# Kernel tuning notes

Hardware: AMD Instinct MI355X
Metric: run time of the kernel (lower is better)

## Reference

```python
import math
import jax, jax.numpy as jnp
from jax import lax
import numpy as np

D_MODEL = 1024
BATCH = 16
SEQ = 4096
DEPTH = 2
DEC_BATCH = 1
DEC_SEQ = 16384

HEAD_DIM = 64
H_NA = 4
H_DIL = 6
H_GDN = 6
W_NA = H_NA * HEAD_DIM
W_DIL = H_DIL * HEAD_DIM
W_GDN = H_GDN * HEAD_DIM
GRID_W = 64
NA_KH = 8
NA_KW = 16
NA_QB = 16
NA_BAND = 32
DIL_PATTERN = ((128, 1), (512, 4), (2048, 16))
DIL_HPG = H_DIL // len(DIL_PATTERN)
BAND_Q = 64
ROPE_THETA = 10000.0
GDN_CHUNK = 64
CONV_K = 5
N_EXPERTS = 16
D_EXPERT = 2048
EC_FACTOR = 2
N_BRANCH = 3
D_IN = 3 * W_NA + 3 * W_DIL + 4 * W_GDN + 4 * H_GDN + N_BRANCH * D_MODEL
DN_ALPHA = (2 * DEPTH) ** 0.25
DN_BETA = (8 * DEPTH) ** -0.25
LN_EPS = 1e-5
NORM_EPS = 1e-6


def layer_norm(x, g, b):
    xf = x.astype(jnp.float32)
    mu = jnp.mean(xf, axis=-1, keepdims=True)
    var = jnp.mean(jnp.square(xf - mu), axis=-1, keepdims=True)
    return ((xf - mu) * lax.rsqrt(var + LN_EPS) * g + b).astype(x.dtype)


def rope(x, pos):
    half = x.shape[-1] // 2
    inv = ROPE_THETA ** (-jnp.arange(half, dtype=jnp.float32) / half)
    ang = pos.astype(jnp.float32)[:, None] * inv[None, :]
    cos, sin = jnp.cos(ang)[:, None, :], jnp.sin(ang)[:, None, :]
    x1, x2 = x[..., :half], x[..., half:]
    return jnp.concatenate([x1 * cos - x2 * sin, x1 * sin + x2 * cos], axis=-1)


def neighbourhood_attention(q, k, v, rpb):
    b, s, h, dh = q.shape
    rows = s // GRID_W
    kh = min(NA_KH, rows)
    n_cb = GRID_W // NA_QB
    r = jnp.arange(rows)
    row_idx = jnp.clip(r - kh // 2, 0, rows - kh)[:, None] + jnp.arange(kh)[None, :]
    band_start = jnp.clip(jnp.arange(n_cb) * NA_QB - (NA_BAND - NA_QB) // 2, 0, GRID_W - NA_BAND)
    col_idx = band_start[:, None] + jnp.arange(NA_BAND)[None, :]
    qc = jnp.arange(n_cb)[:, None] * NA_QB + jnp.arange(NA_QB)[None, :]
    win_start = jnp.clip(qc - NA_KW // 2, 0, GRID_W - NA_KW)
    kcol = col_idx[:, None, :]
    col_ok = (kcol >= win_start[:, :, None]) & (kcol < win_start[:, :, None] + NA_KW)
    dr = row_idx - r[:, None] + (NA_KH - 1)
    dc = jnp.clip(kcol - qc[:, :, None], -(NA_KW - 1), NA_KW - 1) + (NA_KW - 1)
    bias = rpb[:, dr[:, None, None, :, None], dc[None, :, :, None, :]]
    qg = q.astype(jnp.float32).reshape(b, rows, n_cb, NA_QB, h, dh) * dh ** -0.5
    kg = k.astype(jnp.float32).reshape(b, rows, GRID_W, h, dh)
    vg = v.astype(jnp.float32).reshape(b, rows, GRID_W, h, dh)
    gi_r, gi_c = row_idx[:, None, :, None], col_idx[None, :, None, :]
    kn = kg[:, gi_r, gi_c]
    vn = vg[:, gi_r, gi_c]
    sc = jnp.einsum('brjqhd,brjiwhd->bhrjqiw', qg, kn) + bias
    sc = jnp.where(col_ok[:, :, None, :], sc, -jnp.inf)
    p = jax.nn.softmax(sc, axis=(-2, -1))
    o = jnp.einsum('bhrjqiw,brjiwhd->brjqhd', p, vn)
    return o.reshape(b, s, h * dh)


def banded_attention(q, k, v, half):
    n, L, h, dh = q.shape
    qb = min(BAND_Q, L)
    nb = -(-L // qb)
    Lp = nb * qb
    width = qb + 2 * half
    qp = jnp.pad(q.astype(jnp.float32), ((0, 0), (0, Lp - L), (0, 0), (0, 0))).reshape(n, nb, qb, h, dh)
    pad_kv = ((0, 0), (half, Lp - L + half), (0, 0), (0, 0))
    kp = jnp.pad(k.astype(jnp.float32), pad_kv)
    vp = jnp.pad(v.astype(jnp.float32), pad_kv)
    starts = jnp.arange(nb) * qb
    kidx = starts[:, None] + jnp.arange(width)[None, :]
    kb = kp[:, kidx]
    vb = vp[:, kidx]
    qpos = starts[:, None] + jnp.arange(qb)[None, :]
    kpos = (kidx - half)[:, None, :]
    valid = (jnp.abs(qpos[:, :, None] - kpos) <= half) & (kpos >= 0) & (kpos < L)
    sc = jnp.einsum('nbqhd,nbkhd->nhbqk', qp, kb) * dh ** -0.5
    sc = jnp.where(valid, sc, -jnp.inf)
    m = jnp.max(sc, axis=-1, keepdims=True)
    p = jnp.exp(sc - m)
    den = jnp.sum(p, axis=-1)
    den_t = jnp.moveaxis(den, 1, -1)
    o = jnp.einsum('nhbqk,nbkhd->nbqhd', p, vb) / den_t[..., None]
    o = o.reshape(n, Lp, h, dh)[:, :L]
    m_t = jnp.moveaxis(m[..., 0], 1, -1).reshape(n, Lp, h)[:, :L]
    return o, m_t, den_t.reshape(n, Lp, h)[:, :L]


def dilated_attention(q, k, v):
    b, s, h, dh = q.shape
    outs, maxes, dens = [], [], []
    for g, (win, dil) in enumerate(DIL_PATTERN):
        lo, hi = g * DIL_HPG, (g + 1) * DIL_HPG
        half = win // (2 * dil)
        L = s // dil

        def to_classes(t):
            t = t[:, :, lo:hi].reshape(b, L, dil, DIL_HPG, dh)
            return jnp.swapaxes(t, 1, 2).reshape(b * dil, L, DIL_HPG, dh)

        def from_classes(t):
            rest = t.shape[2:]
            return jnp.swapaxes(t.reshape(b, dil, L, *rest), 1, 2).reshape(b, s, *rest)

        o, m, den = banded_attention(to_classes(q), to_classes(k), to_classes(v), half)
        outs.append(from_classes(o))
        maxes.append(from_classes(m))
        dens.append(from_classes(den))
    o = jnp.stack(outs)
    m = jnp.stack(maxes)
    den = jnp.stack(dens)
    wgt = den * jnp.exp(m - jnp.max(m, axis=0))
    o = jnp.sum(wgt[..., None] * o, axis=0) / jnp.sum(wgt, axis=0)[..., None]
    return o.reshape(b, s, DIL_HPG * dh)


def centred_depthwise_conv(x, w):
    c = x.shape[-1]
    return lax.conv_general_dilated(x, w[:, None, :].astype(x.dtype), window_strides=(1,),
                                    padding=[(CONV_K // 2, CONV_K // 2)],
                                    dimension_numbers=('NWC', 'WIO', 'NWC'), feature_group_count=c)


def l2_normalize(x):
    return x * lax.rsqrt(jnp.sum(jnp.square(x), axis=-1, keepdims=True) + NORM_EPS)


def gated_delta_chunked(q, k, v, beta, g):
    b, s, h, dk = q.shape
    c = GDN_CHUNK
    n = s // c

    def chunks(t):
        return jnp.moveaxis(t.reshape(b, n, c, h, -1), 3, 1)

    q = chunks(q) * dk ** -0.5
    k = chunks(k)
    v = chunks(v)
    beta = jnp.moveaxis(beta.reshape(b, n, c, h), 3, 1)
    gc = jnp.cumsum(jnp.moveaxis(g.reshape(b, n, c, h), 3, 1), axis=-1)
    incl = jnp.tril(jnp.ones((c, c), bool))
    strict = jnp.tril(jnp.ones((c, c), bool), -1)
    diff = gc[..., :, None] - gc[..., None, :]
    decay = jnp.where(incl, jnp.exp(jnp.where(incl, diff, 0.0)), 0.0)
    kb = k * beta[..., None]
    a_mat = jnp.where(strict, jnp.einsum('bhnid,bhnjd->bhnij', kb, k) * decay, 0.0)
    eye = jnp.eye(c, dtype=a_mat.dtype)
    t_mat = lax.linalg.triangular_solve(a_mat + eye, jnp.broadcast_to(eye, a_mat.shape),
                                        left_side=True, lower=True, unit_diagonal=True)
    w = jnp.einsum('bhnij,bhnjd->bhnid', t_mat, kb * jnp.exp(gc)[..., None])
    u = jnp.einsum('bhnij,bhnjd->bhnid', t_mat, v * beta[..., None])
    intra = jnp.where(incl, jnp.einsum('bhnid,bhnjd->bhnij', q, k) * decay, 0.0)
    q_dec = q * jnp.exp(gc)[..., None]
    k_dec = k * jnp.exp(gc[..., -1:] - gc)[..., None]
    g_last = jnp.exp(gc[..., -1])

    def step(state, inp):
        q_i, k_i, u_i, w_i, intra_i, gl_i = inp
        v_new = u_i - jnp.einsum('bhcd,bhde->bhce', w_i, state)
        o_i = jnp.einsum('bhcd,bhde->bhce', q_i, state) + jnp.einsum('bhij,bhje->bhie', intra_i, v_new)
        state = state * gl_i[..., None, None] + jnp.einsum('bhcd,bhce->bhde', k_i, v_new)
        return state, o_i

    xs = tuple(jnp.moveaxis(t, 2, 0) for t in (q_dec, k_dec, u, w, intra, g_last))
    state0 = jnp.zeros((b, h, dk, v.shape[-1]), q.dtype)
    _, o = lax.scan(step, state0, xs)
    o = jnp.moveaxis(jnp.moveaxis(o, 0, 2), 1, 3)
    return o.reshape(b, s, h, -1)


def gdn_branch(q, k, v, z, b_logit, a_logit, conv_w, a_log, dt_bias, norm_w):
    b, s, _ = q.shape
    qkv = jax.nn.silu(centred_depthwise_conv(jnp.concatenate([q, k, v], axis=-1), conv_w)).astype(jnp.float32)
    q, k, v = jnp.split(qkv, 3, axis=-1)
    q = l2_normalize(q.reshape(b, s, H_GDN, HEAD_DIM))
    k = l2_normalize(k.reshape(b, s, H_GDN, HEAD_DIM))
    v = v.reshape(b, s, H_GDN, HEAD_DIM)
    beta = jax.nn.sigmoid(b_logit.astype(jnp.float32)).reshape(b, s, 2, H_GDN)
    g = -jnp.exp(a_log) * jax.nn.softplus(a_logit.astype(jnp.float32).reshape(b, s, 2, H_GDN) + dt_bias)
    o_fwd = gated_delta_chunked(q, k, v, beta[:, :, 0], g[:, :, 0])
    rev = lambda t: jnp.flip(t, axis=1)
    o_bwd = rev(gated_delta_chunked(rev(q), rev(k), rev(v), rev(beta[:, :, 1]), rev(g[:, :, 1])))
    o = o_fwd + o_bwd
    o = o * lax.rsqrt(jnp.mean(jnp.square(o), axis=-1, keepdims=True) + NORM_EPS) * norm_w
    return o.reshape(b, s, W_GDN) * jax.nn.silu(z.astype(jnp.float32))


def token_mixer(x, w_in, na_rpb, conv_w, a_log, dt_bias, gdn_norm_w, w_br_na, w_br_dil, w_br_gdn, w_out):
    b, s, _ = x.shape
    proj = jnp.einsum('bsd,de->bse', x, w_in)
    sizes = (W_NA,) * 3 + (W_DIL,) * 3 + (W_GDN,) * 4 + (2 * H_GDN, 2 * H_GDN, N_BRANCH * D_MODEL)
    offsets = [int(o) for o in np.cumsum(sizes)[:-1]]
    qa, ka, va, qd, kd, vd, qc, kc, vc, zc, bc, ac, gates = jnp.split(proj, offsets, axis=-1)
    heads = lambda t, h: t.reshape(b, s, h, HEAD_DIM)
    o_na = neighbourhood_attention(heads(qa, H_NA), heads(ka, H_NA), heads(va, H_NA), na_rpb)
    pos = jnp.arange(s)
    o_dil = dilated_attention(rope(heads(qd, H_DIL).astype(jnp.float32), pos),
                              rope(heads(kd, H_DIL).astype(jnp.float32), pos), heads(vd, H_DIL))
    o_gdn = gdn_branch(qc, kc, vc, zc, bc, ac, conv_w, a_log, dt_bias, gdn_norm_w)
    gate = jax.nn.sigmoid(gates.astype(jnp.float32)).reshape(b, s, N_BRANCH, D_MODEL)
    br_na = jnp.einsum('bsw,wd->bsd', o_na.astype(x.dtype), w_br_na)
    br_dil = jnp.einsum('bsw,wd->bsd', o_dil.astype(x.dtype), w_br_dil)
    br_gdn = jnp.einsum('bsw,wd->bsd', o_gdn.astype(x.dtype), w_br_gdn)
    merged = gate[:, :, 0] * br_na + gate[:, :, 1] * br_dil + gate[:, :, 2] * br_gdn
    return jnp.einsum('bsd,de->bse', merged.astype(x.dtype), w_out)


def expert_choice_ffn(x, w_router, w_up, w_gate, w_down):
    b, s, d = x.shape
    n = b * s
    t = x.reshape(n, d)
# ... rest of the reference not shown
```

## Files before the change

kernel.hip:

```cpp
#include <hip/hip_runtime.h>
#include <stdint.h>
#include <stdio.h>

#define LAS __attribute__((address_space(3)))
#define DI __device__ __forceinline__
typedef unsigned short bf16_t;
typedef short bf16x8 __attribute__((ext_vector_type(8)));
typedef float f32x4 __attribute__((ext_vector_type(4)));
typedef float f32x2 __attribute__((ext_vector_type(2)));
typedef float f32x16 __attribute__((ext_vector_type(16)));
typedef unsigned u32x4 __attribute__((ext_vector_type(4)));
typedef unsigned u32x2 __attribute__((ext_vector_type(2)));
typedef __bf16 bf16x2v __attribute__((ext_vector_type(2)));

#ifndef MK_N_LAUNCHES
#define MK_N_LAUNCHES 1
#endif

constexpr int D = 1024, T_ALL = 81920, T_P = 65536, T_S = 16384, SLABMAX = 32768, NSLAB = 3;
constexpr int DIN = 6552, NPROJ = 3584;
constexpr int C_QA = 0, C_KA = 256, C_VA = 512, C_QD = 768, C_KD = 1152, C_VD = 1536, C_QC = 1920, C_KC = 2304, C_VC = 2688, C_ZC = 3072;
constexpr int NE = 16, DE = 2048, CAP_P = 8192, CAP_S = 2048, CAP = CAP_P + CAP_S;
constexpr float ALPHA = 1.41421356237f, LN_EPS = 1e-5f, NORM_EPS = 1e-6f;
constexpr size_t MiB = 1u << 20;
// ... 97 lines not shown
#define PG8_WAIT_L(n) asm volatile("s_waitcnt lgkmcnt(" #n ")" ::: "memory")
#define PG8_BAR __builtin_amdgcn_s_barrier()
#define PG8_SCHED __builtin_amdgcn_sched_barrier(0)
    Unit cur, nxt; int ui = 0;
    if (!S.next(0, cur)) return;
    f32x4 acc[2][2][4][2];
#pragma unroll
    for (int a = 0; a < 2; ++a)
#pragma unroll
        for (int b = 0; b < 2; ++b)
#pragma unroll
            for (int m = 0; m < 4; ++m)
#pragma unroll
                for (int n = 0; n < 2; ++n) acc[a][b][m][n] = (f32x4){0.f, 0.f, 0.f, 0.f};
    typedef int v4i_ __attribute__((ext_vector_type(4))); typedef int v8i_ __attribute__((ext_vector_type(8)));
    bf16x8 At[4][2], B0[2][2], B1[2][2]; v8i_ At8[4], B08[2], B18[2];
    int fp8_unit_scale = 0x7F7F7F7F; asm volatile("" : "+v"(fp8_unit_scale));
    const char* cA = (const char*)g.A + (size_t)cur.pm * tstep; const char* cB = (const char*)g.Bt + (size_t)cur.pn * tstep;
    S.a_ready(cur);
    PG8_STAGE(PG8_SB(0, 0), cB, voffB); PG8_STAGE(PG8_SA(0, 0), cA, voffA); PG8_STAGE(PG8_SB(0, 1), cB + hstep, voffB); PG8_STAGE(PG8_SA(0, 1), cA + hstep, voffA);
    if (wr == 1) PG8_BAR;
    PG8_WAIT_V(4); PG8_BAR;
    PG8_STAGE(PG8_SB(1, 0), cB + kstep, voffB); PG8_STAGE(PG8_SA(1, 0), cA + kstep, voffA); PG8_STAGE(PG8_SB(1, 1), cB + hstep + kstep, voffB);
    PG8_WAIT_V(6); PG8_BAR;
    for (;;) {
        const bool has_next = S.next(ui + 1, nxt);
        const char* nA = has_next ? (const char*)g.A + (size_t)nxt.pm * tstep : cA; const char* nB = has_next ? (const char*)g.Bt + (size_t)nxt.pn * tstep : cB;
        for (int t = 0; t < nt; t += 2) {
            const bool last = (t == nt - 2);
            const char* a1 = cA + (size_t)(t + 1) * kstep;
            const char* a2 = last ? nA : cA + (size_t)(t + 2) * kstep; const char* b2 = last ? nB : cB + (size_t)(t + 2) * kstep;
            const char* a3 = a2 + kstep; const char* b3 = b2 + kstep;
            if (last && has_next) S.a_ready(nxt);
            if constexpr (Epi::SEG) { if (t == 4 || t == 6) { int tz = tid; asm volatile("" : "+v"(tz)); const int wz = __builtin_amdgcn_readfirstlane(tz >> 6), lz = tz & 63; E.mid(acc, cur, t == 4 ? 0 : 1, wz >> 2, wz & 3, lz & 15, lz >> 4); } }
            PG8_LDB(B0, 0, 0); PG8_SCHED; PG8_LDA(At, 0, 0); PG8_STAGE(PG8_SA(1, 1), a1 + hstep, voffA);
            PG8_WAIT_L(8); PG8_BAR; PG8_WAIT_L(0); PG8_MMA(0, 0, At, B0); PG8_BAR; PG8_SCHED;
            PG8_LDB(B1, 0, 1); PG8_STAGE(PG8_SB(0, 0), b2, voffB);
            PG8_BAR; PG8_WAIT_L(0); PG8_MMA(0, 1, At, B1); PG8_BAR;
            PG8_LDA(At, 0, 1); PG8_STAGE(PG8_SA(0, 0), a2, voffA);
            PG8_BAR; PG8_WAIT_L(0); PG8_MMA(1, 0, At, B0); PG8_BAR; PG8_SCHED;
            PG8_STAGE(PG8_SB(0, 1), b2 + hstep, voffB);
            PG8_WAIT_V(6); PG8_BAR; PG8_MMA(1, 1, At, B1); PG8_BAR;
            PG8_LDB(B0, 1, 0); PG8_SCHED; PG8_LDA(At, 1, 0); PG8_STAGE(PG8_SA(0, 1), a2 + hstep, voffA);
            PG8_WAIT_L(8); PG8_BAR; PG8_WAIT_L(0); PG8_MMA(0, 0, At, B0); PG8_BAR; PG8_SCHED;
            PG8_LDB(B1, 1, 1); PG8_STAGE(PG8_SB(1, 0), b3, voffB);
            PG8_BAR; PG8_WAIT_L(0); PG8_MMA(0, 1, At, B1); PG8_BAR;
            PG8_LDA(At, 1, 1); PG8_STAGE(PG8_SA(1, 0), a3, voffA);
            PG8_BAR; PG8_WAIT_L(0); PG8_MMA(1, 0, At, B0); PG8_BAR; PG8_SCHED;
            PG8_STAGE(PG8_SB(1, 1), b3 + hstep, voffB);
            PG8_WAIT_V(6); PG8_BAR; PG8_MMA(1, 1, At, B1); PG8_BAR;
        }
        if constexpr (Epi::FP8) asm volatile("s_nop 15\n\ts_nop 15\n\ts_nop 15" ::: "memory");
        { int tz = tid; asm volatile("" : "+v"(tz)); const int wz = __builtin_amdgcn_readfirstlane(tz >> 6), lz = tz & 63;
          E(acc, cur, wz >> 2, wz & 3, lz & 15, lz >> 4); } S.done(cur);
        if (!has_next) break;
#pragma unroll
        for (int a = 0; a < 2; ++a)
#pragma unroll
            for (int b = 0; b < 2; ++b)
#pragma unroll
                for (int m = 0; m < 4; ++m)
#pragma unroll
                    for (int n = 0; n < 2; ++n) acc[a][b][m][n] = (f32x4){0.f, 0.f, 0.f, 0.f};
        cur = nxt; cA = nA; cB = nB; ++ui;
    }
    PG8_WAIT_V(0);
    if (wr == 0) PG8_BAR;
    PG8_BAR;
#undef PG8_SA
#undef PG8_SB
#undef PG8_STAGE
#undef PG8_LDA
#undef PG8_LD8
#undef PG8_LDB
#undef PG8_MMA
#undef PG8_WAIT_V
#undef PG8_WAIT_L
#undef PG8_BAR
#undef PG8_SCHED
}

struct EpiInProj {
    static constexpr bool PERM = true, SEG = false, FP8 = false;
    bf16_t* O; float* BA;
    __device__ __forceinline__ void operator()(const f32x4 (&acc)[2][2][4][2], const Unit& u, int wr, int wc, int fr, int fq) const {
        const int row0 = u.pm * BM + wr * 64 + fr, col0 = u.pn * BM + wc * 32 + 8 * fq;
        const bool sig = false, ba = (u.pn == 13) && (wc == 0) && (fq < 3);
#pragma unroll
        for (int ai = 0; ai < 2; ++ai)
#pragma unroll
            for (int m = 0; m < 4; ++m) { int row = row0 + ai * HALF + m * 16; asm volatile("" : "+v"(row)); bf16_t* rowp = O + (size_t)row * NPROJ + col0;
#pragma unroll
                for (int bj = 0; bj < 2; ++bj) { f32x4 v0 = acc[ai][bj][m][0], v1 = acc[ai][bj][m][1];
                    if (sig) {
#pragma unroll
                        for (int j = 0; j < 4; ++j) { v0[j] = sigmoidf_(v0[j]); v1[j] = sigmoidf_(v1[j]); } }
                    u32x4 w; w.x = pk2(v0[0], v0[1]); w.y = pk2(v0[2], v0[3]); w.z = pk2(v1[0], v1[1]); w.w = pk2(v1[2], v1[3]);
                    *(u32x4*)(rowp + bj * HALF) = w;
                    if (bj == 1 && ba) { float* bp = BA + (size_t)row * 32 + 8 * fq; *(f32x4*)bp = v0; *(f32x4*)(bp + 4) = v1; } } }
    }
};
struct EpiGates {
    static constexpr bool PERM = true, SEG = false, FP8 = true;
    unsigned char* G;
    static __device__ __forceinline__ unsigned q4(const f32x4& v) { unsigned r = 0u;
#pragma unroll
        for (int j = 0; j < 4; ++j) { const float t = __builtin_amdgcn_exp2f(v[j] * (-0.03125f * 1.44269504088896f));
            r = __builtin_amdgcn_cvt_pk_u8_f32(fmaxf(frcp(__builtin_fmaf(t, 1.0f / 255.0f, 1.0f / 255.0f)), 1.0f), j, r); }
        return r; }
    __device__ __forceinline__ void operator()(const f32x4 (&acc)[2][2][4][2], const Unit& u, int wr, int wc, int fr, int fq) const {
#pragma unroll
        for (int ai = 0; ai < 2; ++ai)
#pragma unroll
            for (int m = 0; m < 4; ++m) {
                unsigned boff = (unsigned)(((u.pm * 12 + u.pn) * (16 * 512) + ((wr * 4 + wc) * 64 + fq * 16 + fr)) * 8 + ((ai * 4 + m) * 2) * 4096); asm volatile("" : "+v"(boff));
#pragma unroll
                for (int bj = 0; bj < 2; ++bj) { u32x2 w; w.x = q4(acc[ai][bj][m][0]); w.y = q4(acc[ai][bj][m][1]);
                    *(u32x2*)(G + (boff + bj * 4096)) = w; }
                asm volatile("" ::: "memory"); }
    }
};
struct EpiGateCat {
    static constexpr bool PERM = true, SEG = true, FP8 = false;
    const u32x2* GT; bf16_t* MB;
    static __device__ __forceinline__ float ub(unsigned x, int j) { return (float)((x >> (8 * j)) & 0xffu); }
    __device__ __forceinline__ void mid(f32x4 (&acc)[2][2][4][2], const Unit& u, int seg, int wr, int wc, int fr, int fq) const {
        {
            int toff = (wr * 4 + wc) * 64 + fq * 16 + fr; asm volatile("" : "+v"(toff));
            const u32x2* ga = GT + ((size_t)u.pm * 12 + seg * 4 + u.pn) * (16 * 512) + toff; const u32x2* gb = ga + (size_t)4 * 16 * 512;
            u32x2 A_[2][4][2], B_[2][4][2];
#pragma unroll
            for (int ai = 0; ai < 2; ++ai)
#pragma unroll
                for (int m = 0; m < 4; ++m)
#pragma unroll
                    for (int bj = 0; bj < 2; ++bj) { A_[ai][m][bj] = ga[((ai * 4 + m) * 2 + bj) * 512]; B_[ai][m][bj] = gb[((ai * 4 + m) * 2 + bj) * 512]; }
#pragma unroll
            for (int ai = 0; ai < 2; ++ai)
#pragma unroll
                for (int m = 0; m < 4; ++m)
#pragma unroll
                    for (int bj = 0; bj < 2; ++bj) { const u32x2 a_ = A_[ai][m][bj], b_ = B_[ai][m][bj]; f32x4& v0 = acc[ai][bj][m][0]; f32x4& v1 = acc[ai][bj][m][1];
#pragma unroll
                        for (int j = 0; j < 4; ++j) { v0[j] *= ub(a_.x, j) * frcp(ub(b_.x, j)); v1[j] *= ub(a_.y, j) * frcp(ub(b_.y, j)); } }
            asm volatile("" ::: "memory"); }
    }
    __device__ __forceinline__ void operator()(const f32x4 (&acc)[2][2][4][2], const Unit& u, int wr, int wc, int fr, int fq) const {
        const int row0 = u.pm * BM + wr * 64 + fr, col0 = u.pn * BM + wc * 32 + 8 * fq;
#pragma unroll
        for (int ai = 0; ai < 2; ++ai) {
            int rowb = row0 + ai * HALF; asm volatile("" : "+v"(rowb)); bf16_t* mp0 = MB + (size_t)rowb * D + col0;
            int toff = (wr * 4 + wc) * 64 + fq * 16 + fr; asm volatile("" : "+v"(toff));
            const u32x2* gc = GT + ((size_t)u.pm * 12 + 8 + u.pn) * (16 * 512) + toff;
            u32x2 gw[4][2];
#pragma unroll
            for (int m = 0; m < 4; ++m)
#pragma unroll
                for (int bj = 0; bj < 2; ++bj) gw[m][bj] = gc[((ai * 4 + m) * 2 + bj) * 512];
#pragma unroll
            for (int m = 0; m < 4; ++m)
#pragma unroll
                for (int bj = 0; bj < 2; ++bj) { const u32x2 g_ = gw[m][bj]; const f32x4 v0 = acc[ai][bj][m][0] * (1.0f / 255.0f), v1 = acc[ai][bj][m][1] * (1.0f / 255.0f); u32x4 w;
                    w.x = pk2(v0[0] * ub(g_.x, 0), v0[1] * ub(g_.x, 1)); w.y = pk2(v0[2] * ub(g_.x, 2), v0[3] * ub(g_.x, 3)); w.z = pk2(v1[0] * ub(g_.y, 0), v1[1] * ub(g_.y, 1)); w.w = pk2(v1[2] * ub(g_.y, 2), v1[3] * ub(g_.y, 3));
                    *(u32x4*)(mp0 + (size_t)(m * 16) * D + bj * HALF) = w; }
            asm volatile("" ::: "memory"); }
    }
};
struct EpiRes {
    static constexpr bool PERM = true, SEG = false, FP8 = false;
    const bf16_t* XR; bf16_t* H;
    __device__ __forceinline__ void operator()(const f32x4 (&acc)[2][2][4][2], const Unit& u, int wr, int wc, int fr, int fq) const {
        const int row0 = u.pm * BM + wr * 64 + fr, col0 = u.pn * BM + wc * 32 + 8 * fq;
#pragma unroll
        for (int ai = 0; ai < 2; ++ai) {
            int rowb = row0 + ai * HALF; asm volatile("" : "+v"(rowb)); const size_t off0 = (size_t)rowb * D + col0;
            u32x4 xr[4][2];
#pragma unroll
            for (int m = 0; m < 4; ++m)
#pragma unroll
                for (int bj = 0; bj < 2; ++bj) xr[m][bj] = *(const u32x4*)(XR + off0 + (size_t)(m * 16) * D + bj * HALF);
#pragma unroll
            for (int m = 0; m < 4; ++m)
#pragma unroll
                for (int bj = 0; bj < 2; ++bj) { const u32x4 x = xr[m][bj]; const f32x4 v0 = acc[ai][bj][m][0], v1 = acc[ai][bj][m][1]; u32x4 w;
                    w.x = pk2(bflo(x.x) * ALPHA + v0[0], bfhi(x.x) * ALPHA + v0[1]); w.y = pk2(bflo(x.y) * ALPHA + v0[2], bfhi(x.y) * ALPHA + v0[3]);
                    w.z = pk2(bflo(x.z) * ALPHA + v1[0], bfhi(x.z) * ALPHA + v1[1]); w.w = pk2(bflo(x.w) * ALPHA + v1[2], bfhi(x.w) * ALPHA + v1[3]);
                    *(u32x4*)(H + off0 + (size_t)(m * 16) * D + bj * HALF) = w; }
            asm volatile("" ::: "memory"); }
    }
};
struct EpiSwiglu {
    static constexpr bool PERM = true, SEG = false, FP8 = true;
    unsigned char* HID;
// ... 64 lines not shown
        if (sum == G) break;
        __builtin_amdgcn_s_sleep(1);
        if ((++sp & 255u) == 0u) { if (xb_ld(&bar[XB_TMO])) break; if (sp > XB_SPIN_CAP) { atomicAdd(&bar[XB_TMO], 1u); break; } }
    }
    nloc = mine > 0u ? mine : 1u; nx = cnt > 0u ? cnt : 1u;
}
__device__ __forceinline__ void xcd_barrier(const XcdBarrier& b) {
    asm volatile("s_waitcnt vmcnt(0)" ::: "memory");
    __syncthreads();
    if (threadIdx.x == 0) {
        unsigned* bar = b.bar; asm volatile("" : "+s"(bar));
        __builtin_amdgcn_s_waitcnt(0);
        unsigned nloc = b.st[0], nx = b.st[1];
        if (nloc == 0u) { xcd_barrier_complete(bar, b.x, nloc, nx); b.st[0] = nloc; b.st[1] = nx; }
        const unsigned old = xb_add(&bar[XB_XSUB(b.x)], 1u);
        const unsigned gen = old / nloc;
        if (old + 1u == (gen + 1u) * nloc) {
            __builtin_amdgcn_fence(__ATOMIC_RELEASE, "agent");
            asm volatile("s_waitcnt vmcnt(0)" ::: "memory");
            const unsigned og = xb_add(&bar[XB_TOP], 1u);
            const unsigned tg = og / nx;
            if (og + 1u == (tg + 1u) * nx) xb_add(&bar[XB_TOPGEN], 1u);
            else XB_SPIN(xb_ld(&bar[XB_TOPGEN]) == tg, bar);
            __builtin_amdgcn_fence(__ATOMIC_ACQUIRE, "agent");
            xb_add(&bar[XB_XGEN(b.x)], 1u);
            asm volatile("s_waitcnt vmcnt(0)" ::: "memory");
        } else {
            XB_SPIN(xb_ld(&bar[XB_XGEN(b.x)]) == gen, bar);
            __builtin_amdgcn_fence(__ATOMIC_ACQUIRE, "agent");
            asm volatile("s_waitcnt vmcnt(0)" ::: "memory");
        }
    }
    __syncthreads();
}

struct Args { const float* in[20]; float* out; unsigned char* ws; int ph_lo, ph_hi; };
typedef const __attribute__((address_space(4))) Args* KArgs;
DI KArgs kargs() { KArgs p = (KArgs)__builtin_amdgcn_kernarg_segment_ptr(); asm volatile("" : "+s"(p)); return p; }
struct Ctx {
    float* out; unsigned char* ws;
    int tid, lane, wave, G, bid;
    int layer, slab;
    int nseq, seqlen;
    int stok, sbase;
    int dry;
};
#define WSP(T, off) ((T*)(c.ws + (off)))
#define BIGP(T, off) ((T*)(c.ws + WS_BIG + (off)))

__device__ const float INV_FREQ[32] = {1.000000000e+00f, 7.498942018e-01f, 5.623413324e-01f, 4.216965139e-01f, 3.162277639e-01f, 2.371373773e-01f, 1.778279394e-01f, 1.333521456e-01f, 1.000000015e-01f, 7.498942316e-02f, 5.623413250e-02f, 4.216964915e-02f, 3.162277490e-02f, 2.371373773e-02f, 1.778279431e-02f, 1.333521400e-02f, 9.999999776e-03f, 7.498942316e-03f, 5.623413250e-03f, 4.216964822e-03f, 3.162277630e-03f, 2.371373819e-03f, 1.778279431e-03f, 1.333521446e-03f, 1.000000047e-03f, 7.498941850e-04f, 5.623413017e-04f, 4.216965172e-04f, 3.162277571e-04f, 2.371373703e-04f, 1.778279402e-04f, 1.333521504e-04f};
DI void tr_item(const float* src, long src_ld, int src_col0, int nvalid, int kvalid, bf16_t* dst, long dst_ld, int dst_row0, int k0, LAS float* scr, int lane) {
    float tv[32];
#pragma unroll
    for (int i = 0; i < 32; ++i) { const int kk = 2 * i + (lane >> 5), cc = lane & 31;
        tv[i] = 0.f; if ((k0 + kk) < kvalid && cc < nvalid) tv[i] = src[(size_t)(k0 + kk) * src_ld + src_col0 + cc]; }
#pragma unroll
    for (int i = 0; i < 32; ++i) { const int kk = 2 * i + (lane >> 5), cc = lane & 31; scr[kk * 33 + cc] = tv[i]; }
    asm volatile("s_waitcnt lgkmcnt(0)" ::: "memory");
    const int c8 = lane & 7;
#pragma unroll
    for (int j = 0; j < 4; ++j) { const int n = (lane >> 3) + 8 * j; const LAS float* s = scr + (8 * c8) * 33 + n;
        u32x4 o; o.x = pk2(s[0 * 33], s[1 * 33]); o.y = pk2(s[2 * 33], s[3 * 33]); o.z = pk2(s[4 * 33], s[5 * 33]); o.w = pk2(s[6 * 33], s[7 * 33]);
        *(u32x4*)(dst + (size_t)(dst_row0 + n) * dst_ld + k0 + 8 * c8) = o; }
    asm volatile("s_waitcnt lgkmcnt(0)" ::: "memory");
}
DI void tr_item8(const float* src, long src_ld, int src_col0, int kvalid, unsigned char* dst, long dst_ld, int dst_row0, int k0, float scale, LAS float* scr, int lane) {
    float tv[32];
#pragma unroll
    for (int i = 0; i < 32; ++i) { const int kk = 2 * i + (lane >> 5), cc = lane & 31; tv[i] = 0.f; if ((k0 + kk) < kvalid) tv[i] = src[(size_t)(k0 + kk) * src_ld + src_col0 + cc]; }
#pragma unroll
    for (int i = 0; i < 32; ++i) { const int kk = 2 * i + (lane >> 5), cc = lane & 31; scr[kk * 33 + cc] = tv[i]; }
    asm volatile("s_waitcnt lgkmcnt(0)" ::: "memory");
    const int c8 = lane & 7;
#pragma unroll
    for (int j = 0; j < 4; ++j) { const int n = (lane >> 3) + 8 * j; const LAS float* s = scr + (8 * c8) * 33 + n;
        u32x2 o; o.x = pk4_fp8(s[0 * 33] * scale, s[1 * 33] * scale, s[2 * 33] * scale, s[3 * 33] * scale); o.y = pk4_fp8(s[4 * 33] * scale, s[5 * 33] * scale, s[6 * 33] * scale, s[7 * 33] * scale);
        *(u32x2*)(dst + (size_t)(dst_row0 + n) * dst_ld + k0 + 8 * c8) = o; }
    asm volatile("s_waitcnt lgkmcnt(0)" ::: "memory");
}
DI void phase_weights(KArgs args, LAS unsigned char* lds, const Ctx& c) {
    const int l = c.layer, lane = c.lane;
    LAS float* scr = (LAS float*)(lds + c.wave * 8448);
    const int gw = c.bid * 8 + c.wave, NGW = c.G * 8;
    constexpr int I_IN = 16 * 112 + 16 * 96, I_NA = 4 * 32, I_DIL = 2 * 32, I_GDN = 6 * 32, I_OUT = 16 * 32, I_GU1 = 16 * 128, I_D1 = 32 * 32;
    constexpr int NITEMS = I_IN + I_NA + I_DIL + I_GDN + I_OUT + 16 * I_GU1 + 16 * I_D1;
    for (int it = gw; it < NITEMS; it += NGW) {
        int r = it;
        const float* src; long sld; int sc0, nv = 32, kv; bf16_t* dst; long dld; int dr0, k0;
        if (r < 16 * 112) { const int kb = r / 112, nb = r % 112, n0 = 32 * nb; src = args->in[2] + (size_t)l * D * DIN; sld = DIN; kv = D;
            sc0 = n0; nv = 3480 - n0; if (nv < 0) { nv = 0; sc0 = 0; } if (nv > 32) nv = 32;
            dst = WSP(bf16_t, WS_WIN); dld = D; dr0 = n0; k0 = 64 * kb; }
        else if (r < I_IN) { const int q = r - 16 * 112, kb = q / 96, nb = q % 96;
            tr_item8(args->in[2] + (size_t)l * D * DIN, DIN, 3480 + 32 * nb, D, WSP(unsigned char, WS_WG8), D, 32 * nb, 64 * kb, 32.0f, scr, lane); continue; }
        else if ((r -= I_IN) < I_NA) { const int kb = r / 32, nb = r % 32; src = args->in[8] + (size_t)l * 256 * D; sld = D; sc0 = 32 * nb; kv = 256; dst = WSP(bf16_t, WS_WBR); dld = 768; dr0 = 32 * nb; k0 = 64 * kb; }
        else if ((r -= I_NA) < I_DIL) { const int kb = r / 32, nb = r % 32; src = args->in[9] + (size_t)l * 128 * D; sld = D; sc0 = 32 * nb; kv = 128; dst = WSP(bf16_t, WS_WBR) + 256; dld = 768; dr0 = 32 * nb; k0 = 64 * kb; }
        else if ((r -= I_DIL) < I_GDN) { const int kb = r / 32, nb = r % 32; src = args->in[10] + (size_t)l * 384 * D; sld = D; sc0 = 32 * nb; kv = 384; dst = WSP(bf16_t, WS_WBR) + 384; dld = 768; dr0 = 32 * nb; k0 = 64 * kb; }
        else if ((r -= I_GDN) < I_OUT) { const int kb = r / 32, nb = r % 32; src = args->in[11] + (size_t)l * D * D; sld = D; sc0 = 32 * nb; kv = D; dst = WSP(bf16_t, WS_WOUT); dld = D; dr0 = 32 * nb; k0 = 64 * kb; }
        else if ((r -= I_OUT) < 16 * I_GU1) { const int e = r / I_GU1, q = r % I_GU1, kb = q / 128, nb = q % 128, n0 = 32 * nb, j = n0 >> 8, rr = n0 & 255;
            tr_item8((rr < 128 ? args->in[16] : args->in[15]) + ((size_t)l * NE + e) * D * DE, DE, 128 * j + (rr & 127), D, WSP(unsigned char, WS_WGU) + (size_t)e * 4096 * D, D, n0, 64 * kb, 32.0f, scr, lane); continue; }
        else { r -= 16 * I_GU1; const int e = r / I_D1, q = r % I_D1, kb = q / 32, nb = q % 32;
            tr_item8(args->in[17] + ((size_t)l * NE + e) * DE * D, D, 32 * nb, DE, WSP(unsigned char, WS_WD) + (size_t)e * D * DE, DE, 32 * nb, 64 * kb, 32.0f, scr, lane); continue; }
        tr_item(src, sld, sc0, nv, kv, dst, dld, dr0, k0, scr, lane);
    }
    if (l == 0) {
        for (int t = gw; t < T_ALL; t += NGW) {
            const float* xr = (t < T_P) ? args->in[0] + (size_t)t * D : args->in[1] + (size_t)(t - T_P) * D;
            bf16_t* o = WSP(bf16_t, WS_XB) + (size_t)t * D;
#pragma unroll
            for (int j = 0; j < 4; ++j) { const f32x4 v = *(const f32x4*)(xr + 4 * lane + 256 * j); u32x2 w; w.x = pk2(v[0], v[1]); w.y = pk2(v[2], v[3]); *(u32x2*)(o + 4 * lane + 256 * j) = w;
                *(unsigned*)(WSP(unsigned char, WS_XB8) + (size_t)t * D + 4 * lane + 256 * j) = pk4_fp8(v[0], v[1], v[2], v[3]); }
        }
        float* cs = WSP(float, WS_CS);
        for (int i = c.bid * 512 + c.tid; i < 16384 * 32; i += c.G * 512) { const int pos = i >> 5, k = i & 31;
            const float inv = INV_FREQ[k];
            const float ang = (float)pos * inv;
            cs[pos * 64 + k] = cosf(ang); cs[pos * 64 + 32 + k] = sinf(ang); }
    }
}

constexpr int TLD = 72, TILEB = 64 * TLD * 2;
DI int tsw(int row) { return ((row >> 4) & 3) << 3; }
template <bool SA = false, bool SB = false> DI f32x16 mm_tile(const LAS bf16_t* A, const LAS bf16_t* Bt, int m0, int n0, int lane) {
    f32x16 acc = zero16(); const int r = lane & 31, hh = lane >> 5; const int sa = SA ? tsw(m0 + r) : 0, sb = SB ? tsw(n0 + r) : 0;
#pragma unroll
    for (int ks = 0; ks < 4; ++ks) { const bf16x8 a = *(const LAS bf16x8*)(A + (m0 + r) * TLD + ((16 * ks + 8 * hh) ^ sa)); const bf16x8 b = *(const LAS bf16x8*)(Bt + (n0 + r) * TLD + ((16 * ks + 8 * hh) ^ sb)); acc = MFMA32(a, b, acc); }
    return acc;
}

constexpr int PI_P0 = 0, PI_P1 = 9216, PI_INTRA = 18432, PI_AM = 27648, PI_TT = 45056, PI_TD0 = 54272, PI_TD1 = 60416, PI_PM = 65024, PI_VEC = 71168, PI_BYTES = 72704;
constexpr int PI_WT = PI_AM, PI_UT = PI_TD0;
struct PrepIn { float bl[2], al[2], cw[2]; };
DI void gdn_prep_loads(KArgs args, const Ctx& c, int pu, PrepIn& in) {
    int tid = c.tid; asm volatile("" : "+v"(tid));
    { const float* cwg = args->in[4] + (size_t)c.layer * 5 * 1152 + 64 * (pu % 6);
#pragma unroll
        for (int k = 0; k < 2; ++k) { int i = tid + 512 * k; i = i < 960 ? i : 959; const int tp = i / 192, r = i % 192; in.cw[k] = cwg[tp * 1152 + (r >> 6) * 384 + (r & 63)]; } }
    const int dir = tid >> 8, tg = tid & 255, head = pu % 6, gch = pu / 6, cps = c.seqlen >> 6, seq = gch / cps, n = gch % cps, ia = tg >> 3, p = tg & 7, tr = ia + 32 * dir;
    const float* BA = BIGP(float, B_BA);
#pragma unroll
    for (int h2 = 0; h2 < 2; ++h2) { const int i = ia + 32 * h2, tokl = dir ? 63 - i : i; const float* bar = BA + (size_t)(seq * c.seqlen + n * 64 + tokl) * 32;
        in.bl[h2] = bar[dir * 6 + head]; in.al[h2] = bar[12 + dir * 6 + head]; }
}
DI void gdn_prep_put_cw(LAS unsigned char* L0, const Ctx& c, const PrepIn& in) {
    int tid = c.tid; asm volatile("" : "+v"(tid)); LAS float* CW = (LAS float*)(L0 + LDS_CW);
    CW[tid] = in.cw[0]; if (tid < 448) CW[tid + 512] = in.cw[1];
}
DI void gdn_prep_pair(KArgs args, LAS unsigned char* L0, const Ctx& c, int pu, PrepIn& in, int pu_next) {
    int tid = c.tid; asm volatile("" : "+v"(tid)); const int lane = tid & 63, wave = __builtin_amdgcn_readfirstlane(tid >> 6), l = c.layer;
    const int dir = wave >> 2, wg = wave & 3, tg = tid & 255, head = pu % 6, gch = pu / 6, inst = (gch * 6 + head) * 2 + dir;
    const int cps = c.seqlen >> 6, seq = gch / cps, n = gch % cps;
    const bf16_t* PROJ = BIGP(bf16_t, B_PROJ); const float* BA = BIGP(float, B_BA);
    unsigned char* G = BIGP(unsigned char, B_GSCR) + (size_t)inst * GSTRIDE;
    LAS unsigned char* L = L0 + dir * PI_BYTES;
    LAS bf16_t* P0 = (LAS bf16_t*)(L + PI_P0); LAS bf16_t* P1 = (LAS bf16_t*)(L + PI_P1); LAS bf16_t* INTRA = (LAS bf16_t*)(L + PI_INTRA);
    LAS float* AM = (LAS float*)(L + PI_AM); LAS bf16_t* TT = (LAS bf16_t*)(L + PI_TT);
    LAS float* TD0 = (LAS float*)(L + PI_TD0); LAS float* TD1 = (LAS float*)(L + PI_TD1); LAS float* PM = (LAS float*)(L + PI_PM);
    LAS float* GV = (LAS float*)(L + PI_VEC); LAS float* BV = GV + 64; LAS float* GC = GV + 128;
    LAS bf16_t* WT = (LAS bf16_t*)(L + PI_WT); LAS bf16_t* UT = (LAS bf16_t*)(L + PI_UT);
    const int ia = tg >> 3, p = tg & 7;
    LAS float* XQ = (LAS float*)(L0 + PI_AM);
    LAS float* XK = (LAS float*)(L0 + PI_TT);
    LAS float* XV = (LAS float*)(L0 + PI_BYTES + PI_AM);
    {   float q1[8], k1[8], v1[8];
#pragma unroll
        for (int j = 0; j < 8; ++j) { q1[j] = 0.f; k1[j] = 0.f; v1[j] = 0.f; }
        const LAS float* cw = (const LAS float*)(L0 + LDS_CW) + 8 * p;
        const int tr = ia + 32 * dir;
        u32x4 rqa[5], rka[5], rva[5];
#pragma unroll
        for (int tp = 0; tp < 5; ++tp) { const int pp = n * 64 + tr + tp - 2, ppc = pp < 0 ? 0 : (pp >= c.seqlen ? c.seqlen - 1 : pp);
            const bf16_t* rp = PROJ + (size_t)(seq * c.seqlen + ppc) * NPROJ + 64 * head + 8 * p;
            rqa[tp] = *(const u32x4*)(rp + C_QC); rka[tp] = *(const u32x4*)(rp + C_KC); rva[tp] = *(const u32x4*)(rp + C_VC); }
#pragma unroll
        for (int tp = 0; tp < 5; ++tp) { const LAS float* w = cw + tp * 192;
            const f32x4 wq0 = *(const LAS f32x4*)w, wq1 = *(const LAS f32x4*)(w + 4), wk0 = *(const LAS f32x4*)(w + 64), wk1 = *(const LAS f32x4*)(w + 68), wv0 = *(const LAS f32x4*)(w + 128), wv1 = *(const LAS f32x4*)(w + 132);
            const int pp = n * 64 + tr + tp - 2; const bool inr = (pp >= 0 && pp < c.seqlen);
// ... 638 lines not shown
            if (cum < kk && kk <= c4) { const int j = kk <= c1 ? 0 : (kk <= c2 ? 1 : (kk <= c3 ? 2 : 3)); const int cb = kk <= c1 ? cum : (kk <= c2 ? c1 : (kk <= c3 ? c2 : c3));
                sh[0] = 2047 - 4 * tid - j; sh[1] = kk - cb; sh[2] = (j == 0 ? c1 : (j == 1 ? c2 : (j == 2 ? c3 : c4))) - cb; } }
        __syncthreads();
        prefix |= ((unsigned)sh[0]) << shift; kk = sh[1]; nbin = sh[2];
        __syncthreads();
    }
    const unsigned thr = prefix;
    int* IDX = WSP(int, WS_IDX) + e * CAP + slot0;
    LAS int* ctr = sh + 8;
    if (tid == 0) ctr[0] = 0;
    __syncthreads();
    const bool ordered = kk < nbin; int tie_run = 0;
    const int lane = tid & 63; const unsigned long long ltm = (1ull << lane) - 1ull;
    for (int it = 0; it < (n >> 11); it += 4) {
        u32x4 x4[4];
#pragma unroll
        for (int k = 0; k < 4; ++k) x4[k] = *(const u32x4*)(v + (it + k) * 2048 + 4 * tid);
#pragma unroll
        for (int k = 0; k < 4; ++k) { const u32x4 x = x4[k];
            int tie_base = 0;
            if (ordered) { const int tiec = (x[0] == thr) + (x[1] == thr) + (x[2] == thr) + (x[3] == thr); int tot; tie_base = tie_run + block_excl_scan(tiec, tmp, tid, tot); tie_run += tot; }
            bool sj[4]; int off[4], tot4 = 0;
#pragma unroll
            for (int j = 0; j < 4; ++j) { bool s_ = x[j] > thr; if (x[j] == thr) { s_ = !ordered || tie_base < kk; ++tie_base; } sj[j] = s_;
                const unsigned long long m = __ballot(s_); off[j] = tot4 + __popcll(m & ltm); tot4 += __popcll(m); }
            int base = 0; if (lane == 0 && tot4 > 0) base = __hip_atomic_fetch_add(ctr, tot4, __ATOMIC_RELAXED, __HIP_MEMORY_SCOPE_WORKGROUP);
            base = __builtin_amdgcn_readfirstlane(base);
#pragma unroll
            for (int j = 0; j < 4; ++j) if (sj[j]) IDX[base + off[j]] = t0 + (it + k) * 2048 + 4 * tid + j; } }
}
DI void phase_gather(KArgs args, LAS unsigned char* L, const Ctx& c) {
    const int lane = c.lane; const int* IDX = WSP(int, WS_IDX); const bf16_t* XB = WSP(bf16_t, WS_XB);
    float* GATEV = WSP(float, WS_GATEV); int* SLOT = WSP(int, WS_SLOT); const float* AFF = WSP(float, WS_AFF);
    for (int row0 = (c.bid * 8 + c.wave) * 4; row0 < NE * CAP; row0 += c.G * 8 * 4) {
        const int e = row0 / CAP, s0 = row0 % CAP; int t[4]; u32x4 a[4], b[4];
#pragma unroll
        for (int k = 0; k < 4; ++k) t[k] = IDX[row0 + k];
#pragma unroll
        for (int k = 0; k < 4; ++k) { const u32x4* src = (const u32x4*)(XB + (size_t)t[k] * D) + 2 * lane; a[k] = src[0]; b[k] = src[1]; }
        u32x4* dst = (u32x4*)(BIGP(unsigned char, (e < 8 ? B_XY0 : B_XY1)) + ((size_t)(e & 7) * CAP + s0) * D);
#pragma unroll
        for (int k = 0; k < 4; ++k) { u32x4 w;
            w.x = pk4_fp8(bflo(a[k].x), bfhi(a[k].x), bflo(a[k].y), bfhi(a[k].y)); w.y = pk4_fp8(bflo(a[k].z), bfhi(a[k].z), bflo(a[k].w), bfhi(a[k].w));
            w.z = pk4_fp8(bflo(b[k].x), bfhi(b[k].x), bflo(b[k].y), bfhi(b[k].y)); w.w = pk4_fp8(bflo(b[k].z), bfhi(b[k].z), bflo(b[k].w), bfhi(b[k].w));
            dst[k * 64 + lane] = w; }
        if (lane < 4) { const int tt = (lane == 0) ? t[0] : (lane == 1) ? t[1] : (lane == 2) ? t[2] : t[3]; SLOT[(size_t)tt * 16 + e] = s0 + lane; GATEV[row0 + lane] = AFF[(size_t)e * T_ALL + tt]; } }
}

__global__ void __launch_bounds__(512, 2) fwd_kernel(Args args) {
    extern __shared__ __attribute__((aligned(16))) unsigned char lds_raw[];
    LAS unsigned char* L = (LAS unsigned char*)lds_raw;
    Ctx c;
    c.out = args.out; c.ws = args.ws;
    c.tid = threadIdx.x; c.lane = c.tid & 63; c.wave = __builtin_amdgcn_readfirstlane(c.tid >> 6); c.G = gridDim.x; c.bid = blockIdx.x;
    c.layer = 0; c.slab = 0; c.nseq = 8; c.seqlen = 4096; c.stok = 32768; c.sbase = 0; c.dry = 0;
    const int lo = args.ph_lo, hi = args.ph_hi;
    volatile LAS unsigned* MISC = (volatile LAS unsigned*)(L + LDS_MISC);
    if (c.tid < 4) MISC[c.tid] = 0u;
    __syncthreads();
    XcdBarrier bar; bar.bar = (unsigned*)(c.ws + WS_CTL) + 1024; bar.x = 0; bar.st = MISC;
    if (hi - lo > 1) bar = xcd_barrier_post((unsigned*)(c.ws + WS_CTL) + 1024, MISC);
    int pc = 0;
#ifndef PHMASK
#define PHMASK 0xFFFF
#endif
#define PHON(k) (((PHMASK) >> (k)) & 1)
#ifndef REPMASK
#define REPMASK 0x0
#endif
#define PH_BEGIN(k) if (PHON(k) && pc >= lo && pc < hi) { { int tz = threadIdx.x; asm volatile("" : "+v"(tz)); c.tid = tz; c.lane = tz & 63; c.wave = __builtin_amdgcn_readfirstlane(tz >> 6); } KArgs ka = kargs(); c.ws = ka->ws; c.out = ka->out; { int b_ = blockIdx.x, g_ = gridDim.x; asm volatile("" : "+s"(b_), "+s"(g_)); c.bid = b_; c.G = g_; } for (int rep_ = 0; rep_ < (((REPMASK) >> (k)) & 1) + 1; ++rep_) { if (rep_) __syncthreads(); c.dry = (rep_ + 1 < (((REPMASK) >> (k)) & 1) + 1);
#ifndef BARREP
#define BARREP 0
#endif
#define PH_END   } if (pc + 1 < hi) { xcd_barrier(bar); if (BARREP) { xcd_barrier(bar); xcd_barrier(bar); } } else { asm volatile("s_waitcnt vmcnt(0)" ::: "memory"); __syncthreads(); } } ++pc;

    for (int layer = 0; layer < 2; ++layer) {
        c.layer = layer;
        PH_BEGIN(0) phase_weights(ka, L, c); PH_END
        for (int slab = 0; slab < NSLAB; ++slab) {
            c.slab = slab; c.nseq = slab < 2 ? 8 : 1; c.seqlen = slab < 2 ? 4096 : 16384; c.stok = slab < 2 ? 32768 : 16384; c.sbase = slab * 32768; const int stok = c.stok; const size_t sbase = (size_t)c.sbase;
            PH_BEGIN(1) {
                const int swp = (c.bid >> 2) & 1;
                for (int k2 = 0; k2 < 2; ++k2) {
                  if ((k2 ^ swp) == 0) { pg8::Gemm g{WSP(bf16_t, WS_XB) + sbase * D, WSP(bf16_t, WS_WIN), stok, 3584, D}; pg8::StaticOrder S; S.init(stok, 3584, c.G, c.bid);
                    pg8::EpiInProj E{BIGP(bf16_t, B_PROJ), BIGP(float, B_BA)};
                    pg8::gemm_phase<pg8::EpiInProj, pg8::StaticOrder>(L, g, S, E); }
                  else { pg8::Gemm g{(const bf16_t*)(WSP(unsigned char, WS_XB8) + sbase * D), (const bf16_t*)WSP(unsigned char, WS_WG8), stok, 3072, D / 2}; pg8::StaticOrder S; S.init(stok, 3072, c.G, c.bid);
                    pg8::EpiGates E{BIGP(unsigned char, B_GATES)};
                    pg8::gemm_phase<pg8::EpiGates, pg8::StaticOrder>(L, g, S, E); } } } PH_END
            PH_BEGIN(2) phase_mix_a(ka, L, c); PH_END
            PH_BEGIN(3) phase_scan(ka, L, c); PH_END
            PH_BEGIN(4) phase_gdn_out(ka, L, c); PH_END
            PH_BEGIN(5) {
                pg8::StaticOrder S; S.init(stok, D, c.G, c.bid);
                pg8::Gemm g{BIGP(bf16_t, B_ONA), WSP(bf16_t, WS_WBR), stok, D, 768}; pg8::EpiGateCat E{BIGP(u32x2, B_GATES), BIGP(bf16_t, B_MERGED)};
                pg8::gemm_phase<pg8::EpiGateCat, pg8::StaticOrder>(L, g, S, E); } PH_END
            PH_BEGIN(6) {
                pg8::Gemm g{BIGP(bf16_t, B_MERGED), WSP(bf16_t, WS_WOUT), stok, D, D}; pg8::StaticOrder S; S.init(stok, D, c.G, c.bid);
                pg8::EpiRes E{WSP(bf16_t, WS_XB) + sbase * D, (bf16_t*)c.out + sbase * D};
                pg8::gemm_phase<pg8::EpiRes, pg8::StaticOrder>(L, g, S, E); } PH_END
#ifndef LN1PROBE
#define LN1PROBE 0
#endif
            PH_BEGIN(7) if (LN1PROBE) { c.dry = 1; phase_ln1(ka, L, c); __syncthreads(); c.dry = 0; } phase_ln1(ka, L, c); PH_END
        }
        PH_BEGIN(8) phase_select(ka, L, c, c.bid < 16 ? 16 + c.bid : -1); PH_END
        PH_BEGIN(9) phase_gather(ka, L, c); PH_END
        for (int half = 0; half < 2; ++half) {
            PH_BEGIN(10) {
                pg8::Gemm g{BIGP(bf16_t, half ? B_XY1 : B_XY0), (const bf16_t*)(WSP(unsigned char, WS_WGU) + (size_t)half * 8 * 4096 * D), 8 * CAP, 8 * 4096, D / 2}; pg8::MoeOrder S; S.init(8, CAP / 256, 16, c.G, c.bid);
                pg8::EpiSwiglu E{BIGP(unsigned char, B_HID)};
                pg8::gemm_phase<pg8::EpiSwiglu, pg8::MoeOrder>(L, g, S, E); } PH_END
            PH_BEGIN(11) {
                pg8::Gemm g{BIGP(bf16_t, B_HID), (const bf16_t*)(WSP(unsigned char, WS_WD) + (size_t)half * 8 * D * DE), 8 * CAP, 8 * D, DE / 2}; pg8::MoeOrder S; S.init(8, CAP / 256, 4, c.G, c.bid);
                pg8::EpiDown E{BIGP(bf16_t, half ? B_XY1 : B_XY0), WSP(float, WS_GATEV) + (size_t)half * 8 * CAP};
                pg8::gemm_phase<pg8::EpiDown, pg8::MoeOrder>(L, g, S, E); } PH_END
        }
        PH_BEGIN(12) phase_ln2(ka, L, c); PH_END
    }
#undef PH_BEGIN
#undef PH_END
}

constexpr int N_PHASES = 2 * (1 + NSLAB * 7 + 2 + 4 + 1);

extern "C" void kernel_launch(void* const* d_in, const int* in_sizes, int n_in, void* d_out, int out_size, void* d_ws, size_t ws_size, hipStream_t stream) {
    static int grid = 0;
    if (grid == 0) {
        if (n_in != 20 || ws_size < WS_END) { fprintf(stderr, "kernel_launch: unexpected n_in %d or ws_size %zu (< %zu)\n", n_in, ws_size, (size_t)WS_END); grid = -1; return; }
        int dev = 0, cus = 0, per_cu = 0;
        if (hipGetDevice(&dev) != hipSuccess || hipDeviceGetAttribute(&cus, hipDeviceAttributeMultiprocessorCount, dev) != hipSuccess) { grid = -1; return; }
        if (hipFuncSetAttribute((const void*)fwd_kernel, hipFuncAttributeMaxDynamicSharedMemorySize, LDS_BYTES) != hipSuccess) { fprintf(stderr, "kernel_launch: hipFuncSetAttribute failed\n"); grid = -1; return; }
        if (hipOccupancyMaxActiveBlocksPerMultiprocessor(&per_cu, (const void*)fwd_kernel, 512, LDS_BYTES) != hipSuccess || per_cu < 1) fprintf(stderr, "kernel_launch: occupancy query says %d\n", per_cu);
        (void)hipGetLastError();
        grid = cus;
    }
    if (grid < 0) return;
    (void)hipMemsetAsync((char*)d_ws + WS_CTL, 0, 1 * MiB, stream);
    Args a{};
    for (int i = 0; i < 20; ++i) a.in[i] = (const float*)d_in[i];
    a.out = (float*)d_out; a.ws = (unsigned char*)d_ws;
#if MK_N_LAUNCHES == 1
    a.ph_lo = 0; a.ph_hi = N_PHASES;
    hipLaunchKernelGGL(fwd_kernel, dim3(grid), dim3(512), LDS_BYTES, stream, a);
#else
    for (int p = 0; p < N_PHASES; ++p) { a.ph_lo = p; a.ph_hi = p + 1; hipLaunchKernelGGL(fwd_kernel, dim3(grid), dim3(512), LDS_BYTES, stream, a); }
#endif
}
```

Measured before the change: 8.034 ms.

## Move first half of input projection columns into the FP8 gate GEMM

The first 1792 columns of the input projection (NA and dilated Q/K/V) are now computed by the FP8 gate GEMM. Their weights are transposed into the FP8 weight buffer with a 32x scale, and the gate epilogue writes bf16 outputs rescaled by 1/32 for tiles past column 3072. The bf16 GEMM handles only the remaining 1792 columns, with a column offset and a shifted beta/alpha tile index. This halves the bf16 GEMM work and shifts it to the faster FP8 path, at the cost of lower precision for the attention Q/K/V projections.

```diff
diff --git a/kernel.hip b/kernel.hip
--- a/kernel.hip
+++ b/kernel.hip
@@ -203,10 +203,10 @@
 
 struct EpiInProj {
     static constexpr bool PERM = true, SEG = false, FP8 = false;
-    bf16_t* O; float* BA;
+    bf16_t* O; float* BA; int cofs, bapn;
     __device__ __forceinline__ void operator()(const f32x4 (&acc)[2][2][4][2], const Unit& u, int wr, int wc, int fr, int fq) const {
-        const int row0 = u.pm * BM + wr * 64 + fr, col0 = u.pn * BM + wc * 32 + 8 * fq;
-        const bool sig = false, ba = (u.pn == 13) && (wc == 0) && (fq < 3);
+        const int row0 = u.pm * BM + wr * 64 + fr, col0 = cofs + u.pn * BM + wc * 32 + 8 * fq;
+        const bool sig = false, ba = (u.pn == bapn) && (wc == 0) && (fq < 3);
 #pragma unroll
         for (int ai = 0; ai < 2; ++ai)
 #pragma unroll
@@ -223,13 +223,25 @@
 };
 struct EpiGates {
     static constexpr bool PERM = true, SEG = false, FP8 = true;
-    unsigned char* G;
+    unsigned char* G; bf16_t* O;
     static __device__ __forceinline__ unsigned q4(const f32x4& v) { unsigned r = 0u;
 #pragma unroll
         for (int j = 0; j < 4; ++j) { const float t = __builtin_amdgcn_exp2f(v[j] * (-0.03125f * 1.44269504088896f));
             r = __builtin_amdgcn_cvt_pk_u8_f32(fmaxf(frcp(__builtin_fmaf(t, 1.0f / 255.0f, 1.0f / 255.0f)), 1.0f), j, r); }
         return r; }
     __device__ __forceinline__ void operator()(const f32x4 (&acc)[2][2][4][2], const Unit& u, int wr, int wc, int fr, int fq) const {
+        if (u.pn >= 12) {
+            const int row0 = u.pm * BM + wr * 64 + fr, col0 = (u.pn - 12) * BM + wc * 32 + 8 * fq;
+#pragma unroll
+            for (int ai = 0; ai < 2; ++ai)
+#pragma unroll
+                for (int m = 0; m < 4; ++m) { int row = row0 + ai * HALF + m * 16; asm volatile("" : "+v"(row)); bf16_t* rowp = O + (size_t)row * NPROJ + col0;
+#pragma unroll
+                    for (int bj = 0; bj < 2; ++bj) { const f32x4 v0 = acc[ai][bj][m][0] * 0.03125f, v1 = acc[ai][bj][m][1] * 0.03125f;
+                        u32x4 w; w.x = pk2(v0[0], v0[1]); w.y = pk2(v0[2], v0[3]); w.z = pk2(v1[0], v1[1]); w.w = pk2(v1[2], v1[3]);
+                        *(u32x4*)(rowp + bj * HALF) = w; }
+                    asm volatile("" ::: "memory"); }
+            return; }
 #pragma unroll
         for (int ai = 0; ai < 2; ++ai)
 #pragma unroll
@@ -460,7 +472,7 @@
     const int l = c.layer, lane = c.lane;
     LAS float* scr = (LAS float*)(lds + c.wave * 8448);
     const int gw = c.bid * 8 + c.wave, NGW = c.G * 8;
-    constexpr int I_IN = 16 * 112 + 16 * 96, I_NA = 4 * 32, I_DIL = 2 * 32, I_GDN = 6 * 32, I_OUT = 16 * 32, I_GU1 = 16 * 128, I_D1 = 32 * 32;
+    constexpr int I_IN = 16 * 112 + 16 * 96 + 16 * 56, I_NA = 4 * 32, I_DIL = 2 * 32, I_GDN = 6 * 32, I_OUT = 16 * 32, I_GU1 = 16 * 128, I_D1 = 32 * 32;
     constexpr int NITEMS = I_IN + I_NA + I_DIL + I_GDN + I_OUT + 16 * I_GU1 + 16 * I_D1;
     for (int it = gw; it < NITEMS; it += NGW) {
         int r = it;
@@ -469,7 +481,10 @@
             sc0 = n0; nv = 3480 - n0; if (nv < 0) { nv = 0; sc0 = 0; } if (nv > 32) nv = 32;
             dst = WSP(bf16_t, WS_WIN); dld = D; dr0 = n0; k0 = 64 * kb; }
         else if (r < I_IN) { const int q = r - 16 * 112, kb = q / 96, nb = q % 96;
-            tr_item8(args->in[2] + (size_t)l * D * DIN, DIN, 3480 + 32 * nb, D, WSP(unsigned char, WS_WG8), D, 32 * nb, 64 * kb, 32.0f, scr, lane); continue; }
+            if (q < 16 * 96) tr_item8(args->in[2] + (size_t)l * D * DIN, DIN, 3480 + 32 * nb, D, WSP(unsigned char, WS_WG8), D, 32 * nb, 64 * kb, 32.0f, scr, lane);
+            else { const int q2 = q - 16 * 96, kb2 = q2 / 56, nb2 = q2 % 56;
+                tr_item8(args->in[2] + (size_t)l * D * DIN, DIN, 32 * nb2, D, WSP(unsigned char, WS_WG8), D, 3072 + 32 * nb2, 64 * kb2, 32.0f, scr, lane); }
+            continue; }
         else if ((r -= I_IN) < I_NA) { const int kb = r / 32, nb = r % 32; src = args->in[8] + (size_t)l * 256 * D; sld = D; sc0 = 32 * nb; kv = 256; dst = WSP(bf16_t, WS_WBR); dld = 768; dr0 = 32 * nb; k0 = 64 * kb; }
         else if ((r -= I_NA) < I_DIL) { const int kb = r / 32, nb = r % 32; src = args->in[9] + (size_t)l * 128 * D; sld = D; sc0 = 32 * nb; kv = 128; dst = WSP(bf16_t, WS_WBR) + 256; dld = 768; dr0 = 32 * nb; k0 = 64 * kb; }
         else if ((r -= I_DIL) < I_GDN) { const int kb = r / 32, nb = r % 32; src = args->in[10] + (size_t)l * 384 * D; sld = D; sc0 = 32 * nb; kv = 384; dst = WSP(bf16_t, WS_WBR) + 384; dld = 768; dr0 = 32 * nb; k0 = 64 * kb; }
@@ -1274,11 +1289,11 @@
             PH_BEGIN(1) {
                 const int swp = (c.bid >> 2) & 1;
                 for (int k2 = 0; k2 < 2; ++k2) {
-                  if ((k2 ^ swp) == 0) { pg8::Gemm g{WSP(bf16_t, WS_XB) + sbase * D, WSP(bf16_t, WS_WIN), stok, 3584, D}; pg8::StaticOrder S; S.init(stok, 3584, c.G, c.bid);
-                    pg8::EpiInProj E{BIGP(bf16_t, B_PROJ), BIGP(float, B_BA)};
+                  if ((k2 ^ swp) == 0) { pg8::Gemm g{WSP(bf16_t, WS_XB) + sbase * D, WSP(bf16_t, WS_WIN) + (size_t)1792 * D, stok, 1792, D}; pg8::StaticOrder S; S.init(stok, 1792, c.G, c.bid);
+                    pg8::EpiInProj E{BIGP(bf16_t, B_PROJ), BIGP(float, B_BA), 1792, 6};
                     pg8::gemm_phase<pg8::EpiInProj, pg8::StaticOrder>(L, g, S, E); }
-                  else { pg8::Gemm g{(const bf16_t*)(WSP(unsigned char, WS_XB8) + sbase * D), (const bf16_t*)WSP(unsigned char, WS_WG8), stok, 3072, D / 2}; pg8::StaticOrder S; S.init(stok, 3072, c.G, c.bid);
-                    pg8::EpiGates E{BIGP(unsigned char, B_GATES)};
+                  else { pg8::Gemm g{(const bf16_t*)(WSP(unsigned char, WS_XB8) + sbase * D), (const bf16_t*)WSP(unsigned char, WS_WG8), stok, 4864, D / 2}; pg8::StaticOrder S; S.init(stok, 4864, c.G, c.bid);
+                    pg8::EpiGates E{BIGP(unsigned char, B_GATES), BIGP(bf16_t, B_PROJ)};
                     pg8::gemm_phase<pg8::EpiGates, pg8::StaticOrder>(L, g, S, E); } } } PH_END
             PH_BEGIN(2) phase_mix_a(ka, L, c); PH_END
             PH_BEGIN(3) phase_scan(ka, L, c); PH_END
```

Result: faster. 7.846 ms (-2.3%).
